# Kernel tuning notes

Measured on AMD Instinct MI355X. Metric: run time of the kernel, lower is better.

The kernel has to match this reference:

```python
"""Hybrid streaming encoder trunk, one inference step, 4 interleaved layers.

Even layers use forgetting attention (FoX); odd layers use a multi-scale causal
pooling mixer (PoolFormer style). Every layer wraps its token mixer in a
macaron pair of half-step SwiGLU FFNs and ends with a gated per-layer input
embedding. Each of the four sub-layers uses DeepNorm post-normalisation:
x <- LayerNorm(ALPHA * x + sublayer(x)).

Inputs:
  x_prompt (BATCH, SEQ, D_MODEL): first SEQ frames of BATCH new streams.
  x_sample (DEC_BATCH, DEC_SEQ, D_MODEL): next frames of DEC_BATCH running streams.
  cache_fox_k / cache_fox_v (N_FOX, DEC_BATCH, PAST_LEN, N_HEADS, HEAD_DIM).
  cache_fox_logf (N_FOX, DEC_BATCH, PAST_LEN, N_HEADS): log forget value per cached row.
  state_pool (N_POOL, DEC_BATCH, POOL_STATE, D_MODEL): last 15 pooling-mixer input rows.
  p_prompt (DEPTH, BATCH, SEQ, PLE_DIM), p_sample (DEPTH, DEC_BATCH, DEC_SEQ, PLE_DIM).
  then the weights.

Returns the tuple
  (y_prompt (BATCH, SEQ, D_MODEL),
   y_sample (DEC_BATCH, DEC_SEQ, D_MODEL),
   new_fox_k_prompt (N_FOX, BATCH, SEQ, N_HEADS, HEAD_DIM),
   new_fox_v_prompt (N_FOX, BATCH, SEQ, N_HEADS, HEAD_DIM),
   new_fox_logf_prompt (N_FOX, BATCH, SEQ, N_HEADS),
   new_pool_prompt (N_POOL, BATCH, POOL_STATE, D_MODEL),
   new_fox_k_sample (N_FOX, DEC_BATCH, DEC_SEQ, N_HEADS, HEAD_DIM),
   new_fox_v_sample (N_FOX, DEC_BATCH, DEC_SEQ, N_HEADS, HEAD_DIM),
   new_fox_logf_sample (N_FOX, DEC_BATCH, DEC_SEQ, N_HEADS),
   new_pool_sample (N_POOL, DEC_BATCH, POOL_STATE, D_MODEL)).
"""
import functools
import jax, jax.numpy as jnp
from jax import lax

D_MODEL = 1024
BATCH = 4
SEQ = 8192
DEPTH = 4
DEC_BATCH = 32
DEC_SEQ = 16
PAST_LEN = 1024

N_MIXERS = 2
N_FOX = (DEPTH + 1) // 2
N_POOL = DEPTH // 2
N_HEADS = 16
HEAD_DIM = D_MODEL // N_HEADS
ATTN_SCALE = HEAD_DIM ** -0.5
Q_BLOCK = 128
D_FF = 2816
PLE_DIM = 256
POOL_WINDOWS = (2, 4, 8, 16)
N_POOL_GROUPS = len(POOL_WINDOWS)
POOL_GROUP = D_MODEL // N_POOL_GROUPS
POOL_STATE = max(POOL_WINDOWS) - 1
ALPHA = (2.0 * DEPTH) ** 0.25
BETA = (8.0 * DEPTH) ** -0.25
LN_EPS = 1e-5


def _layer_norm(x, g, b):
    xf = x.astype(jnp.float32)
    mu = jnp.mean(xf, axis=-1, keepdims=True)
    var = jnp.mean(jnp.square(xf - mu), axis=-1, keepdims=True)
    return ((xf - mu) * lax.rsqrt(var + LN_EPS) * g + b).astype(x.dtype)


def _post_norm(x, sub, g, b):
    return _layer_norm(ALPHA * x + sub, g, b)


def _swiglu(x, w_in, w_out):
    h = x @ w_in
    a, u = h[..., :D_FF], h[..., D_FF:]
    return (jax.nn.silu(a) * u) @ w_out


def _fox_project(x, w_in, b_f):
    B, T, _ = x.shape
    h = x @ w_in
    qkv = h[..., :3 * D_MODEL].reshape(B, T, 3, N_HEADS, HEAD_DIM)
    logf = jax.nn.log_sigmoid((h[..., 3 * D_MODEL:] + b_f).astype(jnp.float32))
    return qkv[:, :, 0], qkv[:, :, 1], qkv[:, :, 2], logf


def _fox_attend(q, f_q, pos_q, k, v, f_k, pos_k):
    s = jnp.einsum("bqhd,bkhd->bhqk", q, k).astype(jnp.float32) * ATTN_SCALE
    s = s + (f_q[..., :, None] - f_k[..., None, :])
    s = jnp.where(pos_k[None, :] <= pos_q[:, None], s, -jnp.inf)
    w = jax.nn.softmax(s, axis=-1).astype(v.dtype)
    return jnp.einsum("bhqk,bkhd->bqhd", w, v)


def _fox_prompt(x, w_in, b_f, w_o):
    B, S, _ = x.shape
    q, k, v, logf = _fox_project(x, w_in, b_f)
    F = jnp.cumsum(logf, axis=1).transpose(0, 2, 1)
    pos = jnp.arange(S)
    nb = S // Q_BLOCK
    q_blocks = q.reshape(B, nb, Q_BLOCK, N_HEADS, HEAD_DIM).transpose(1, 0, 2, 3, 4)
    f_blocks = F.reshape(B, N_HEADS, nb, Q_BLOCK).transpose(2, 0, 1, 3)
    p_blocks = pos.reshape(nb, Q_BLOCK)

    def one_block(args):
        qb, fb, pb = args
        return _fox_attend(qb, fb, pb, k, v, F, pos)

    o = lax.map(one_block, (q_blocks, f_blocks, p_blocks))
    o = o.transpose(1, 0, 2, 3, 4).reshape(B, S, D_MODEL)
    return o @ w_o, (k, v, logf)


def _fox_sample(x, cache_k, cache_v, cache_logf, w_in, b_f, w_o):
    B, T, _ = x.shape
    P = cache_k.shape[1]
    q, k, v, logf = _fox_project(x, w_in, b_f)
    logf_all = jnp.concatenate([cache_logf.astype(jnp.float32), logf], axis=1)
    F = jnp.cumsum(logf_all, axis=1).transpose(0, 2, 1)
    k_all = jnp.concatenate([cache_k, k.astype(cache_k.dtype)], axis=1)
    v_all = jnp.concatenate([cache_v, v.astype(cache_v.dtype)], axis=1)
    pos = jnp.arange(P + T)
    o = _fox_attend(q, F[:, :, P:], pos[P:], k_all, v_all, F, pos)
    return o.reshape(B, T, D_MODEL) @ w_o, (k, v, logf)


def _pool_mix(x_ext, n_hist, w_pool, scale):
    B, L, _ = x_ext.shape
    T = L - n_hist
    xf = x_ext.astype(jnp.float32)
    cs = jnp.concatenate([jnp.zeros((B, 1, D_MODEL), jnp.float32), jnp.cumsum(xf, axis=1)], axis=1)
    t = jnp.arange(n_hist, L)
    hi = cs[:, n_hist + 1:]
    groups = []
    for g, w in enumerate(POOL_WINDOWS):
        sl = slice(g * POOL_GROUP, (g + 1) * POOL_GROUP)
        lo_idx = jnp.maximum(t + 1 - w, 0)
        lo = jnp.take(cs[..., sl], lo_idx, axis=1)
        cnt = (t + 1 - lo_idx).astype(jnp.float32)
        groups.append((hi[..., sl] - lo) / cnt[None, :, None])
    pooled = jnp.concatenate(groups, axis=-1) - xf[:, n_hist:]
    pooled = pooled.reshape(B, T, N_POOL_GROUPS, POOL_GROUP).astype(x_ext.dtype)
    y = jnp.einsum("btgc,gcd->btgd", pooled, w_pool).reshape(B, T, D_MODEL)
    return y * scale


def _pool_prompt(x, w_pool, scale):
    return _pool_mix(x, 0, w_pool, scale), (x[:, -POOL_STATE:],)


def _pool_sample(x, state, w_pool, scale):
    ext = jnp.concatenate([state, x.astype(state.dtype)], axis=1)
    return _pool_mix(ext, POOL_STATE, w_pool, scale), (ext[:, -POOL_STATE:],)


def _layer(x, p_i, i, mixer, ln_g, ln_b, ffn_w_in, ffn_w_out, ple_w_proj, ple_w_gate, ple_b_gate):
    x = _post_norm(x, 0.5 * _swiglu(x, ffn_w_in[i, 0], ffn_w_out[i, 0]), ln_g[i, 0], ln_b[i, 0])
    m, state = mixer(x)
    x = _post_norm(x, m, ln_g[i, 1], ln_b[i, 1])
    x = _post_norm(x, 0.5 * _swiglu(x, ffn_w_in[i, 1], ffn_w_out[i, 1]), ln_g[i, 2], ln_b[i, 2])
    gate = jax.nn.sigmoid(x @ ple_w_gate[i] + ple_b_gate[i])
    x = _post_norm(x, (p_i @ ple_w_proj[i]) * gate, ln_g[i, 3], ln_b[i, 3])
    return x, state


def setup_inputs(seed: int = 0) -> dict:
    key = jax.random.key(seed)
    ks = jax.random.split(key, 24)
    f32 = jnp.float32
    nrm = lambda k, shape, s: jax.random.normal(k, shape, f32) * s
    b_f_base = jnp.linspace(1.0, 5.0, N_HEADS, dtype=f32)
    return {
        "x_prompt": nrm(ks[0], (BATCH, SEQ, D_MODEL), 1.0),
        "x_sample": nrm(ks[1], (DEC_BATCH, DEC_SEQ, D_MODEL), 1.0),
        "cache_fox_k": nrm(ks[2], (N_FOX, DEC_BATCH, PAST_LEN, N_HEADS, HEAD_DIM), 1.0),
        "cache_fox_v": nrm(ks[3], (N_FOX, DEC_BATCH, PAST_LEN, N_HEADS, HEAD_DIM), 1.0),
        "cache_fox_logf": jax.nn.log_sigmoid(3.0 + nrm(ks[4], (N_FOX, DEC_BATCH, PAST_LEN, N_HEADS), 1.0)),
        "state_pool": nrm(ks[5], (N_POOL, DEC_BATCH, POOL_STATE, D_MODEL), 1.0),
        "p_prompt": nrm(ks[6], (DEPTH, BATCH, SEQ, PLE_DIM), 1.0),
        "p_sample": nrm(ks[7], (DEPTH, DEC_BATCH, DEC_SEQ, PLE_DIM), 1.0),
        "ln_g": 1.0 + nrm(ks[8], (DEPTH, 4, D_MODEL), 0.02),
        "ln_b": nrm(ks[9], (DEPTH, 4, D_MODEL), 0.02),
        "ffn_w_in": nrm(ks[10], (DEPTH, 2, D_MODEL, 2 * D_FF), D_MODEL ** -0.5),
        "ffn_w_out": nrm(ks[11], (DEPTH, 2, D_FF, D_MODEL), BETA * D_FF ** -0.5),
        "fox_w_in": jnp.concatenate([
            nrm(ks[12], (N_FOX, D_MODEL, 3 * D_MODEL), D_MODEL ** -0.5),
            nrm(ks[13], (N_FOX, D_MODEL, N_HEADS), 0.5 * D_MODEL ** -0.5)], axis=-1),
        "fox_b_f": b_f_base[None, :] + nrm(ks[14], (N_FOX, N_HEADS), 0.1),
        "fox_w_o": nrm(ks[15], (N_FOX, D_MODEL, D_MODEL), BETA * D_MODEL ** -0.5),
        "pool_w": nrm(ks[16], (N_POOL, N_POOL_GROUPS, POOL_GROUP, POOL_GROUP), BETA * POOL_GROUP ** -0.5),
        "pool_scale": 1.0 + nrm(ks[17], (N_POOL, D_MODEL), 0.02),
        "ple_w_proj": nrm(ks[18], (DEPTH, PLE_DIM, D_MODEL), BETA * PLE_DIM ** -0.5),
        "ple_w_gate": nrm(ks[19], (DEPTH, D_MODEL, D_MODEL), D_MODEL ** -0.5),
        "ple_b_gate": nrm(ks[20], (DEPTH, D_MODEL), 0.02),
    }


def reference(x_prompt, x_sample, cache_fox_k, cache_fox_v, cache_fox_logf, state_pool,
              p_prompt, p_sample, ln_g, ln_b, ffn_w_in, ffn_w_out, fox_w_in, fox_b_f, fox_w_o,
              pool_w, pool_scale, ple_w_proj, ple_w_gate, ple_b_gate):
    shared = dict(ln_g=ln_g, ln_b=ln_b, ffn_w_in=ffn_w_in, ffn_w_out=ffn_w_out,
                  ple_w_proj=ple_w_proj, ple_w_gate=ple_w_gate, ple_b_gate=ple_b_gate)
    yp, ys = x_prompt, x_sample
    kp, vp, fp, poolp = [], [], [], []
    ksm, vsm, fsm, pools = [], [], [], []
    for i in range(DEPTH):
        j = i // N_MIXERS
        if i % N_MIXERS == 0:
            mix_p = functools.partial(_fox_prompt, w_in=fox_w_in[j], b_f=fox_b_f[j], w_o=fox_w_o[j])
            mix_s = functools.partial(_fox_sample, cache_k=cache_fox_k[j], cache_v=cache_fox_v[j],
                                      cache_logf=cache_fox_logf[j], w_in=fox_w_in[j],
                                      b_f=fox_b_f[j], w_o=fox_w_o[j])
            yp, (k1, v1, f1) = _layer(yp, p_prompt[i], i, mix_p, **shared)
            ys, (k2, v2, f2) = _layer(ys, p_sample[i], i, mix_s, **shared)
            kp.append(k1); vp.append(v1); fp.append(f1)
            ksm.append(k2); vsm.append(v2); fsm.append(f2)
        else:
            mix_p = functools.partial(_pool_prompt, w_pool=pool_w[j], scale=pool_scale[j])
            mix_s = functools.partial(_pool_sample, state=state_pool[j], w_pool=pool_w[j], scale=pool_scale[j])
            yp, (s1,) = _layer(yp, p_prompt[i], i, mix_p, **shared)
            ys, (s2,) = _layer(ys, p_sample[i], i, mix_s, **shared)
            poolp.append(s1); pools.append(s2)
    return (yp, ys, jnp.stack(kp), jnp.stack(vp), jnp.stack(fp), jnp.stack(poolp),
            jnp.stack(ksm), jnp.stack(vsm), jnp.stack(fsm), jnp.stack(pools))
```

## Files before the change

kernel.hip:

```cpp
#include <hip/hip_runtime.h>
#include <hip/hip_bf16.h>
#include <cstdio>
#include <cstdint>
#include <cmath>

constexpr int D = 1024, NB = 4, SEQ = 8192, DEPTH = 4, DECB = 32, DECS = 16, PAST = 1024, NH = 16, HD = 64, DFF = 2816, PLE = 256;
constexpr int MP = NB * SEQ;
constexpr int MS = DECB * DECS;
constexpr int M = MP + MS;
constexpr float LN_EPS = 1e-5f;
constexpr float ALPHA = 1.6817928305074292f;
constexpr float LOG2E = 1.4426950408889634f;
constexpr float C2 = 0.125f * 1.4426950408889634f;

__device__ __forceinline__ float xadd16(float x) { auto r = __builtin_amdgcn_permlane16_swap(__float_as_uint(x), __float_as_uint(x), false, false); return __uint_as_float(r[0]) + __uint_as_float(r[1]); }
__device__ __forceinline__ float xadd32(float x) { auto r = __builtin_amdgcn_permlane32_swap(__float_as_uint(x), __float_as_uint(x), false, false); return __uint_as_float(r[0]) + __uint_as_float(r[1]); }
__device__ __forceinline__ float xmax16(float x) { auto r = __builtin_amdgcn_permlane16_swap(__float_as_uint(x), __float_as_uint(x), false, false); return fmaxf(__uint_as_float(r[0]), __uint_as_float(r[1])); }
__device__ __forceinline__ float xmax32(float x) { auto r = __builtin_amdgcn_permlane32_swap(__float_as_uint(x), __float_as_uint(x), false, false); return fmaxf(__uint_as_float(r[0]), __uint_as_float(r[1])); }
__device__ __forceinline__ float bperm(float v, int src_lane) { return __uint_as_float((unsigned)__builtin_amdgcn_ds_bpermute(src_lane << 2, (int)__float_as_uint(v))); }

typedef _Float16 h16x2 __attribute__((ext_vector_type(2)));
typedef _Float16 h16x8 __attribute__((ext_vector_type(8)));
#ifndef Z_MODE
#define Z_MODE 1
// ... 421 lines not shown
    for(int ks=0;ks<4;++ks){
      asm volatile("ds_read_b64_tr_b16 %0,%1 offset:%c2":"=&v"(lo[ks]):"v"(vb),"i"(d0*4096+ks*1024):"memory");
      asm volatile("ds_read_b64_tr_b16 %0,%1 offset:%c2":"=&v"(hi[ks]):"v"(vb),"i"(d0*4096+ks*1024+512):"memory");}
    asm volatile("s_waitcnt lgkmcnt(0)":::"memory");SBAR();
    #define PK(k) (bf16x8){lo[k][0],lo[k][1],lo[k][2],lo[k][3],hi[k][0],hi[k][1],hi[k][2],hi[k][3]}
    o[d0]=__builtin_amdgcn_mfma_f32_32x32x16_bf16(pa0,PK(0),o[d0],0,0,0);
    o[d0]=__builtin_amdgcn_mfma_f32_32x32x16_bf16(pa1,PK(1),o[d0],0,0,0);
    o[d0]=__builtin_amdgcn_mfma_f32_32x32x16_bf16(pa2,PK(2),o[d0],0,0,0);
    o[d0]=__builtin_amdgcn_mfma_f32_32x32x16_bf16(pa3,PK(3),o[d0],0,0,0);
    #undef PK
  }
}
typedef __attribute__((address_space(3))) const f32x4a* lds_f4ptr;
__device__ __forceinline__ void pre(f32x16&p0,f32x16&p1,lds_cptr gl,int t,int hi,float c0){
  const lds_cptr gt=gl+(64*t+4*hi)*4;
  #pragma unroll
  for(int a=0;a<4;++a){ const f32x4a g0=*(lds_f4ptr)(gt+a*32), g1=*(lds_f4ptr)(gt+128+a*32);
    #pragma unroll
    for(int i=0;i<4;++i){p0[4*a+i]=c0-g0[i];p1[4*a+i]=c0-g1[i];} }
}
#ifndef ATTN_STORE16
#define ATTN_STORE16(p,v) (*(u32x4*)(p)=(v))
#endif
template<int THRL> __device__ __forceinline__ void attn_unit(int b,int h,int qb,const bf16*Q,const bf16*__restrict__ K,const bf16*__restrict__ V,bf16*O,const float*__restrict__ Gbh,char*shm,const int tid,const float skip,unsigned*qctr,volatile __attribute__((address_space(3))) unsigned*tknext){
  const int lane=tid&63,r32=lane&31,hi=lane>>5; const int wid=__builtin_amdgcn_readfirstlane(tid>>6);
  const long rowbase=(long)b*SEQ; const int q0=qb*QB;
  const bf16*Qw=Q+(rowbase+q0+wid*QBLK)*DM+h*D;
  const unsigned lds0=(unsigned)(uintptr_t)shm;
  float*wsf=(float*)(shm+LDS_WS)+wid*64;
  const lds_cptr shm3=(lds_cptr)shm;
  __attribute__((address_space(3))) float* gw=(__attribute__((address_space(3))) float*)(shm3+LDS_G);
  unsigned nxt_=0u; if(qctr&&tid==0)nxt_=__hip_atomic_fetch_add(qctr,1u,__ATOMIC_RELAXED,__HIP_MEMORY_SCOPE_AGENT);
  for(int i=tid*4;i<q0+QB;i+=NW*64*4) *(__attribute__((address_space(3))) f32x4a*)(gw+i)=*(const f32x4a*)(Gbh+i);
  const float gq=Gbh[q0+wid*QBLK+r32];
  asm volatile("s_waitcnt vmcnt(0) lgkmcnt(0)":::"memory");
  if(qctr&&tid==0)tknext[0]=nxt_;
  asm volatile("s_waitcnt lgkmcnt(0)\n\ts_barrier":::"memory");
  int t0;
  { const int NT0=(q0+QB)/KVBLK; const float gtop=gw[q0];
    int T=lane; const float g1=gw[64*(T<NT0?T:NT0-1)+63]; const bool sk1=(T<NT0)&&(gtop-g1<-skip);
    T+=64; const float g2=gw[64*(T<NT0?T:NT0-1)+63]; const bool sk2=(T<NT0)&&(gtop-g2<-skip);
    t0=(__popcll(__ballot(sk1))+__popcll(__ballot(sk2)))&~1; if(t0>NT0-4)t0=NT0-4; t0=__builtin_amdgcn_readfirstlane(t0); }
  const bf16*Kh=K+(rowbase+(long)t0*KVBLK)*DM+h*D,*Vh=V+(rowbase+(long)t0*KVBLK)*DM+h*D;
  const lds_cptr gl=shm3+LDS_G+t0*KVBLK*4;
  const bf16*ksrc=Kh+(long)lane*DM+wid*8;
  const bf16*vsrc=Vh+(long)(16*(wid&3)+(lane>>2))*DM+(wid>>2)*32+(lane&3)*8;
  const unsigned kdst=lds0+LDS_K+wid*1024, vdst=lds0+LDS_V+wid*1024;
  #define DMA_K(t,slot) glds16(ksrc+(long)(t)*KVBLK*DM,(unsigned)__builtin_amdgcn_readfirstlane(kdst+(slot)))
  #define DMA_V(t,slot) glds16(vsrc+(long)(t)*KVBLK*DM,(unsigned)__builtin_amdgcn_readfirstlane(vdst+(slot)))
  const int vb0=(int)(lds0+LDS_V)+((lane>>4)&1)*32+(lane&3)*8+(4*hi+((lane&15)>>2))*64;
  const char*Kbase=shm+LDS_K; bf16x8 kf[8];
  const lds_cptr kp0=shm3+LDS_K+hi*1024+r32*16; const lds_cptr vp0=shm3+LDS_V+((lane>>4)&1)*32+(lane&3)*8+(4*hi+((lane&15)>>2))*64;
  const int NT=(q0+QB)/KVBLK-t0;
  DMA_K(0,0);DMA_V(0,0);DMA_K(1,SLOTB);
  bf16x8 qr[4];
  #pragma unroll
  for(int d0=0;d0<4;++d0)qr[d0]=*reinterpret_cast<const bf16x8*>(&Qw[(long)r32*DM+d0*16+hi*8]);
  float mhat=0.f,l_reg=0.f;f32x16 o[2];o[0]=f32x16{};o[1]=f32x16{};
  const int qrel=wid*QBLK+r32;
  #define CMASK(P0,P1,t) do{int jb_=(t)-(NT-4); if(jb_>=0&&wid<2*jb_+2)cmask(P0,P1,jb_,qrel,hi);}while(0)
  bool resc=false;
  #define START(P0,P1) do{ const float rm=rowmax(P0,P1); resc=false; \
    { const float dl=rm; mhat=fadd_s(mhat,dl); \
      _Pragma("unroll") for(int r=0;r<16;++r){P0[r]=fsub_s(P0[r],dl);P1[r]=fsub_s(P1[r],dl);} } \
    _Pragma("unroll") for(int r=0;r<16;++r)P0[r]=__builtin_amdgcn_exp2f(P0[r]); }while(0)
  #define RESC() do{ if(resc){ asm volatile("s_waitcnt lgkmcnt(0)":::"memory"); \
      _Pragma("unroll") for(int d_=0;d_<2;++d_) _Pragma("unroll") for(int r=0;r<16;++r)o[d_][r]*=wsf[crow(r,hi)]; } }while(0)
  f32x16 pA0,pA1,pB0,pB1;
  int sl_prev=0,sl_cur=0,sl_next=SLOTB;
  #define ROT() do{sl_prev=sl_cur;sl_cur=sl_next;sl_next=(sl_next==(NSLOT-1)*SLOTB)?0:sl_next+SLOTB;}while(0)
  DMA_K(2,2*SLOTB);
  WAIT_BAR(3);
  pre(pA0,pA1,gl,0,hi,gq);
  qkt(pA0,pA1,Kbase,qr,r32,hi);asm volatile("s_nop 15\n\ts_nop 7":"+v"(pA0),"+v"(pA1));
  CMASK(pA0,pA1,0);
  START(pA0,pA1);
  _Pragma("unroll") for(int r=0;r<16;++r)pA1[r]=__builtin_amdgcn_exp2f(pA1[r]);
  WAIT_BAR(0);
  DMA_K(3,0);DMA_V(1,SLOTB);
  ROT();
  kload8(kf,kp0+sl_cur);
  WAIT_BAR(2);
  s16x4 vlo[8],vhi[8]; u32x4 pw0,pw1,pw2,pw3;
  #define PKW(P,B) cvtpk_s(P[B],P[B+1])
  #define PAF(k) __builtin_bit_cast(bf16x8,pw##k)
  #define VFR(i) (bf16x8){vlo[i][0],vlo[i][1],vlo[i][2],vlo[i][3],vhi[i][0],vhi[i][1],vhi[i][2],vhi[i][3]}
  #define PIN(x) asm volatile("":"+v"(x))
  #define MX3(a,b,c) __builtin_fmaxf(__builtin_fmaxf((a),(b)),(c))
  #define GAPA(MF,A0,A1,A2,A3,W0,W1,PW) do{ MF; sacc+=A0; sacc+=A1; sacc+=A2; sacc+=A3; PIN(sacc); W0; W1; PIN(PW); SBAR(); }while(0)
  #define EX(v) __builtin_amdgcn_exp2f(v)
  #define GAPB(MF,X,B) do{ MF; X[B]=EX(X[B]); X[B+1]=EX(X[B+1]); X[B+2]=EX(X[B+2]); X[B+3]=EX(X[B+3]); PIN(X); SBAR(); }while(0)
  #define VRD(i) do{ vlo[i]=vtr(vp_+(((i)>>2)*4096+((i)&3)*1024)); vhi[i]=vtr(vp_+(((i)>>2)*4096+((i)&3)*1024+512)); }while(0)
  #define KRD(G,j) do{ if(G){ kload2(kf,kp0+sl_next,j); SBAR(); } }while(0)
  #define STEP(C0,C1,P0,P1,t,GK,GV,GL) do{ SBAR(); \
    pre(C0,C1,gl,(t),hi,gq-mhat); SBAR(); \
// ... 76 lines not shown
  #undef DMA_V
  #undef CMASK
  #undef START
  #undef RESC
  #undef ROT
}
constexpr int ATTN_LDS_BYTES=LDS_BYTES;
struct AttnUnit { int bh; int qb; };
struct StaticOrder {
  int vcu;
  __device__ __forceinline__ explicit StaticOrder(int grid,int block):vcu((block%8)*(grid/8)+block/8){}
  __device__ __forceinline__ bool next(int i,AttnUnit&u)const{ if(i>=8)return false; const int s=vcu&7,k=i&3; u.bh=(vcu>>3)+32*(i>>2); u.qb=(k==0)?s:(k==1)?15-s:(k==2)?16+s:31-s; return true; }
};
#undef SBAR
#undef WAIT_BAR
}

constexpr int NWAVES = 8;
#ifndef MK_PER_PHASE
#define MK_PER_PHASE 0
#endif
constexpr size_t MiB = 1u << 20;
constexpr size_t WS_CTL = 0, CTL_ZERO_BYTES = 64 * 1024;
constexpr size_t WS_VEC = 1 * MiB;
constexpr size_t WS_WFIN = 2 * MiB;
constexpr size_t WS_WFOUT = WS_WFIN + 88 * MiB;
constexpr size_t WS_WQKV = WS_WFOUT + 44 * MiB;
constexpr size_t WS_WGATE = WS_WQKV + 12 * MiB;
constexpr size_t WS_WWO = WS_WGATE + 1 * MiB;
constexpr size_t WS_WPOOL = WS_WWO + 4 * MiB;
constexpr size_t WS_WPROJ = WS_WPOOL + 1 * MiB;
constexpr size_t WS_WGW = WS_WPROJ + 2 * MiB;
constexpr size_t WS_Z = WS_WGW + 8 * MiB;
constexpr size_t WS_ZB0 = WS_Z + 130 * MiB, WS_ZB1 = WS_ZB0 + 65 * MiB;
constexpr size_t WS_ST0 = WS_ZB1 + 65 * MiB, WS_ST1 = WS_ST0 + 9 * MiB;
constexpr size_t WS_R = WS_ST1 + 9 * MiB;
constexpr size_t WS_PB = WS_R + 195 * MiB;
constexpr size_t WS_G = WS_PB + 65 * MiB;
constexpr size_t WS_END = WS_G + 2 * MiB;
static_assert(WS_Z == 162 * MiB && WS_END == 702 * MiB, "d_ws map");
static_assert((size_t)M * D * 4 <= 130 * MiB && (size_t)M * D * 2 <= 65 * MiB && (size_t)M * 64 * 4 <= 9 * MiB && (size_t)M * DFF * 2 <= 195 * MiB && (size_t)4 * M * PLE * 2 <= 65 * MiB, "d_ws sizes");
constexpr int V_ONES = 0, V_ZEROS = 1024, V_FIN = 2048, V_QKV = V_FIN + 8 * 11264, V_GATE = V_QKV + 2 * 6144, V_GW = V_GATE + 64, V_END = V_GW + 4 * 2048;
static_assert(V_END * 4 <= (int)MiB, "vector region");
constexpr size_t O_YP = 0, O_YS = (size_t)MP * D, O_KP = O_YS + (size_t)MS * D, O_VP = O_KP + 2ull * MP * D, O_FP = O_VP + 2ull * MP * D, O_PP = O_FP + 2ull * MP * NH,
                 O_KS = O_PP + 2ull * NB * 15 * D, O_VS = O_KS + 2ull * MS * D, O_FS = O_VS + 2ull * MS * D, O_PS = O_FS + 2ull * MS * NH, O_END = O_PS + 2ull * DECB * 15 * D;
static_assert(O_END == 172564480ull, "output size");
// ... 132 lines not shown
        if (u.pm == ppm) continue;
        ppm = u.pm;
        if (S.first_same_pm(i, u.pm) != i) continue;
        const int r = F.tid >> 1, h = F.tid & 1;
        const f32x4* p = (const f32x4*)(st + ((size_t)(u.pm * 256 + r) * 64 + h * 32));
        float s = 0.f, q = 0.f;
#pragma unroll
        for (int k = 0; k < 8; ++k) { const f32x4 a = p[k]; s += a[0] + a[2]; q += a[1] + a[3]; }
        const float s2 = bperm(s, F.lane ^ 1), q2 = bperm(q, F.lane ^ 1);
        const float st_ = h ? s2 + s : s + s2, qt_ = h ? q2 + q : q + q2;
        const float mu = st_ * (1.0f / 1024.0f), var = fmaxf(qt_ * (1.0f / 1024.0f) - mu * mu, 0.f);
        if (h == 0) T[i * 256 + r] = (f32x2){mu, 1.0f / sqrtf(var + LN_EPS)};
    }
    __syncthreads();
}

template <class Sched> struct StatsHook { static constexpr bool REAL = true; const Frame& F; const Sched& S; const float* st; __device__ __forceinline__ void operator()() const { stats_to_lds(F, S, st); } };

__device__ __forceinline__ void tr_item(const float* src, int ldsrc, int c0, int K, bf16* dst, const float* g, const float* b, float* gWo, float* bWo, const float* extra, int nvalid, LAS float* scr, int lane, bool f16 = false, int kb = 0, int ke = -1) {
    if (ke < 0) ke = K;
    float gs[4] = {0.f, 0.f, 0.f, 0.f}, bs[4] = {0.f, 0.f, 0.f, 0.f};
    const int c = lane & 7, nb = lane >> 3, nn = lane & 31;
    const float* sp = src + (size_t)(kb + (lane >> 5)) * ldsrc + c0 + nn;
    float cur0[32], cur1[32];
#define TR_LOAD(buf, kk) do { const float* sp_ = sp + (size_t)((kk) - kb) * ldsrc; \
        _Pragma("unroll") for (int i = 0; i < 32; ++i) { buf[i] = (nn < nvalid) ? __builtin_nontemporal_load(sp_) : 0.f; sp_ += 2 * (size_t)ldsrc; asm volatile("" : "+v"(sp_)); } } while (0)
#define TR_STEP(buf, k0) do { \
        _Pragma("unroll") for (int i = 0; i < 32; ++i) scr[(2 * i + (lane >> 5)) * 33 + nn] = buf[i]; \
        if ((k0) + 128 < ke) TR_LOAD(buf, (k0) + 128);               \
        float gk[8], bk[8]; \
        _Pragma("unroll") for (int e = 0; e < 8; ++e) { gk[e] = g ? g[(k0) + 8 * c + e] : 1.0f; bk[e] = b ? b[(k0) + 8 * c + e] : 0.f; } \
        LDS_WAIT(); asm volatile("" ::: "memory"); \
        _Pragma("unroll") for (int j = 0; j < 4; ++j) { const int n = nb + 8 * j; const LAS float* s = scr + (8 * c) * 33 + n; \
            unsigned r[8]; \
            _Pragma("unroll") for (int e = 0; e < 8; ++e) { const float w = s[e * 33]; if (f16) { const _Float16 h = (_Float16)(w * gk[e]); r[e] = __builtin_bit_cast(unsigned short, h); gs[j] += (float)h; } else { r[e] = f2bf(w * gk[e]); gs[j] += bf2f(r[e]); } bs[j] += bk[e] * w; } \
            v4u o; o.x = r[0] | (r[1] << 16); o.y = r[2] | (r[3] << 16); o.z = r[4] | (r[5] << 16); o.w = r[6] | (r[7] << 16); \
            if (n < nvalid) *(GAS v4u*)(dst + (size_t)n * K + (k0) + 8 * c) = o; } \
        LDS_WAIT(); asm volatile("" ::: "memory"); } while (0)
    TR_LOAD(cur0, kb);
    if (kb + 64 < ke) TR_LOAD(cur1, kb + 64);
    for (int k0 = kb; k0 < ke; k0 += 128) {
        TR_STEP(cur0, k0);
        if (k0 + 64 < ke) TR_STEP(cur1, k0 + 64);
    }
#undef TR_LOAD
#undef TR_STEP
    if (gWo) {
#pragma unroll
        for (int j = 0; j < 4; ++j) { float a = gs[j], bb = bs[j];
            a += bperm(a, lane ^ 1); a += bperm(a, lane ^ 2); a += bperm(a, lane ^ 4); bb += bperm(bb, lane ^ 1); bb += bperm(bb, lane ^ 2); bb += bperm(bb, lane ^ 4);
            const int n = nb + 8 * j; if (c == 0 && n < nvalid) { gWo[n] = a; bWo[n] = bb + (extra ? extra[n] : 0.f); } }
    }
}
__device__ __forceinline__ void p0_prologue(Frame& F) {
    LAS float* scr = (LAS float*)(F.lds + RING_OFF + F.wave * 16384);
    const int gw = F.wave * F.G + F.vcu, NGW = F.G * NWAVES;
    constexpr int I_FOUT = 8 * 32 * 4, I_FIN = 8 * 176, I_QKV = 2 * 96, I_WO = 2 * 32, I_GW = 4 * 32, I_PROJ = 4 * 32, I_POOL = 2 * 4 * 8, I_GATE = 2;
    constexpr int NITEMS = I_FOUT + I_FIN + I_QKV + I_WO + I_GW + I_PROJ + I_POOL + I_GATE;
    for (int it = gw; it < NITEMS; it += NGW) {
        int r = it;
        if (r < I_FOUT) { const int f = r / 128, nb = (r % 128) >> 2, kq = r & 3;
            tr_item(F.w_fout + (size_t)f * DFF * D, D, nb * 32, DFF, (bf16*)(F.ws + WS_WFOUT) + (size_t)f * D * DFF + (size_t)nb * 32 * DFF, nullptr, nullptr, nullptr, nullptr, nullptr, 32, scr, F.lane, false, kq * 704, kq * 704 + 704); continue; } r -= I_FOUT;
        if (r < I_FIN) { const int f = r / 176, nb = r % 176, n0 = nb * 32, i = f >> 1, s = f & 1, kin = 4 * i + 2 * s;
            const int pn = n0 >> 8, w = n0 & 255, c0 = (w < 128 ? 0 : DFF) + pn * 128 + (w & 127);
            tr_item(F.w_fin + (size_t)f * D * 2 * DFF, 2 * DFF, c0, D, (bf16*)(F.ws + WS_WFIN) + (size_t)f * 2 * DFF * D + (size_t)n0 * D, kin == 0 ? nullptr : ln_gk(F, kin), kin == 0 ? nullptr : ln_bk(F, kin),
                    F.vec + V_FIN + f * 11264 + n0, F.vec + V_FIN + f * 11264 + 5632 + n0, nullptr, 32, scr, F.lane, !ZBF_E); continue; } r -= I_FIN;
        if (r < I_QKV) { const int j = r / 96, nb = r % 96, n0 = nb * 32, kin = 8 * j + 1;
            tr_item(F.w_fox + (size_t)j * D * 3088, 3088, n0, D, (bf16*)(F.ws + WS_WQKV) + (size_t)j * 3072 * D + (size_t)n0 * D, ln_gk(F, kin), ln_bk(F, kin),
                    F.vec + V_QKV + j * 6144 + n0, F.vec + V_QKV + j * 6144 + 3072 + n0, nullptr, 32, scr, F.lane, !ZBF_O); continue; } r -= I_QKV;
// ... 20 lines not shown
#pragma unroll 1
    for (int i = 0; i < DEPTH; ++i) {
        CVT_STREAM(F.p_p + (size_t)i * MP * PLE, F.PB + (size_t)i * M * PLE, (size_t)MP * PLE, pk2);
        CVT_STREAM(F.p_s + (size_t)i * MS * PLE, F.PB + ((size_t)i * M + MP) * PLE, (size_t)MS * PLE, pk2);
    }
#undef CVT_STREAM
    { const f32x4 idv = {0.f, 32.0f * (1.0f - LN_EPS), 0.f, 32.0f * (1.0f - LN_EPS)}; float* st0 = stk(F, 0);
      for (size_t e = gt * 4; e < (size_t)M * 64; e += GT_ * 4) *(GAS f32x4*)(st0 + e) = idv; }
    if (gw == 0) { for (int e = F.lane; e < 1024; e += 64) { F.vec[V_ONES + e] = 1.0f; F.vec[V_ZEROS + e] = 0.f; } }
}

__device__ __forceinline__ void ln_row_out(const Frame& F, int k, int m, float* dst) {
    float mu, rs; row_stats_full(stk(F, k), m, mu, rs);
    const GAS v2u* zi = (const GAS v2u*)(zbk(F, k) + (size_t)m * D) + F.lane; const GAS f32x4* gi = (const GAS f32x4*)ln_gk(F, k) + F.lane; const GAS f32x4* bi = (const GAS f32x4*)ln_bk(F, k) + F.lane;
    GAS f32x4* o = (GAS f32x4*)dst + F.lane;
#pragma unroll
    for (int j = 0; j < 4; ++j) { const v2u w = zi[64 * j]; const f32x2g lo_ = upz<ZBF_O>(w.x), hi_ = upz<ZBF_O>(w.y); const f32x4 zv = {lo_.x, lo_.y, hi_.x, hi_.y};
        __builtin_nontemporal_store((zv - mu) * rs * gi[64 * j] + bi[64 * j], (f32x4*)(o + 64 * j)); }
}
__device__ __forceinline__ void gate_proj(const Frame& F, int j, int kin) {
    const int gw = F.vcu * NWAVES + F.wave, NGW = F.G * NWAVES, n16 = F.lane & 15, quad = F.lane >> 4;
    const bf16* A = zbk(F, kin); const bf16* W = (const bf16*)(F.ws + WS_WGATE) + (size_t)j * 16 * D;
    const float gWh = F.vec[V_GATE + j * 32 + n16], bWh = F.vec[V_GATE + j * 32 + 16 + n16];
    for (int it = gw; it < M / 16; it += NGW) {
        const int r0 = it * 16;
        f32x4 acc = {0.f, 0.f, 0.f, 0.f};
        const bf16* ap = A + (size_t)(r0 + n16) * D + 8 * quad; const bf16* wp = W + (size_t)n16 * D + 8 * quad;
#pragma unroll 8
        for (int s = 0; s < 32; ++s) { const bf16x8 a = *(const bf16x8*)(ap + 32 * s), b = *(const bf16x8*)(wp + 32 * s); acc = ZBF_O ? __builtin_amdgcn_mfma_f32_16x16x32_bf16(a, b, acc, 0, 0, 0) : __builtin_amdgcn_mfma_f32_16x16x32_f16(__builtin_bit_cast(h16x8, a), __builtin_bit_cast(h16x8, b), acc, 0, 0, 0); }
        float mu = 0.f, rs = 1.f; if (F.lane < 16) row_stats_full(stk(F, kin), r0 + F.lane, mu, rs);
#pragma unroll
        for (int e = 0; e < 4; ++e) { const int rr = 4 * quad + e; const float m_ = bperm(mu, rr), r_ = bperm(rs, rr);
            const float zl = r_ * (acc[e] - m_ * gWh) + bWh;
            const float t_ = __builtin_amdgcn_exp2f(-LOG2E * fabsf(zl));
            const float l1p = (t_ < 0.03f) ? t_ * (1.0f - t_ * (0.5f - t_ * (0.33333334f - 0.25f * t_))) : __builtin_amdgcn_logf(1.0f + t_) * 0.6931471805599453f;
            const float lf = fminf(zl, 0.f) - l1p;
            const int row = r0 + rr;
            float* o = (row < MP) ? F.out + O_FP + ((size_t)j * MP + row) * NH + n16 : F.out + O_FS + ((size_t)j * MS + (row - MP)) * NH + n16;
            *o = lf; }
    }
}
__device__ __forceinline__ void fox_scan(const Frame& F, int j) {
    if (F.bx >= NB * NH) return;
    const int bh = F.bx, b = bh >> 4, h = bh & 15, t0 = F.tid * 16;
    const float* lf = F.out + O_FP + ((size_t)j * MP + (size_t)b * SEQ + t0) * NH + h;
    LAS float* wt = (LAS float*)(F.lds + RING_OFF);
    float v[16]; float run = 0.f;
#pragma unroll
    for (int i = 0; i < 16; ++i) v[i] = lf[(size_t)i * NH];
#pragma unroll
    for (int i = 0; i < 16; ++i) { run += v[i]; v[i] = run; }
    const float incl = wave_incl_scan(run, F.lane);
    if (F.lane == 63) wt[F.wave] = incl;
    __syncthreads();
    float base = incl - run;
#pragma unroll
    for (int w = 0; w < NWAVES; ++w) if (w < F.wave) base += wt[w];
    float* g = F.GT + (size_t)bh * SEQ + t0;
#pragma unroll
    for (int i = 0; i < 4; ++i) *(GAS f32x4*)(g + 4 * i) = (f32x4){(base + v[4 * i]) * LOG2E, (base + v[4 * i + 1]) * LOG2E, (base + v[4 * i + 2]) * LOG2E, (base + v[4 * i + 3]) * LOG2E};
    __syncthreads();
}
__device__ __forceinline__ void sample_attn_item(const Frame& F, int j, int b, int h) {
    const int n16 = F.lane & 15, quad = F.lane >> 4;
    const float* ck = F.ck + ((size_t)(j * DECB + b) * PAST) * D + h * HD; const float* cv = F.cv + ((size_t)(j * DECB + b) * PAST) * D + h * HD;
    const float* clf = F.clf + ((size_t)(j * DECB + b) * PAST) * NH + h;
    const float* kn = F.out + O_KS + ((size_t)j * MS + b * DECS) * D + h * HD; const float* vn = F.out + O_VS + ((size_t)j * MS + b * DECS) * D + h * HD;
    const float* lfn = F.out + O_FS + ((size_t)j * MS + b * DECS) * NH + h;
    bf16* qo = F.R + (size_t)(MP + b * DECS) * D + h * HD;
    LAS float* Fs = (LAS float*)(F.lds + RING_OFF); LAS float* Wm = Fs + 1088; LAS float* Wl = Wm + 128; LAS float* Wo = (LAS float*)(F.lds + RING_OFF + 8192);
    if (F.wave == 0) {
        float v[17]; float run = 0.f;
#pragma unroll
        for (int e = 0; e < 17; ++e) { const int idx = F.lane * 17 + e; float x = 0.f; if (idx < PAST) x = clf[(size_t)idx * NH]; else if (idx < PAST + DECS) x = lfn[(size_t)(idx - PAST) * NH]; v[e] = x; run += x; }
        float acc = wave_incl_scan(run, F.lane) - run;
#pragma unroll
        for (int e = 0; e < 17; ++e) { const int idx = F.lane * 17 + e; acc += v[e]; if (idx < PAST + DECS) Fs[idx] = acc * LOG2E; }
    }
    __syncthreads();
    bf16x8 qf[2];
#pragma unroll
    for (int s = 0; s < 2; ++s) qf[s] = *(const bf16x8*)(qo + (size_t)n16 * D + 32 * s + 8 * quad);
    const float gq = Fs[PAST + n16];
// ... 316 lines not shown
    volatile LAS unsigned* MISC = (volatile LAS unsigned*)(B.lds + MISC_OFF);
    B.wave = __builtin_amdgcn_readfirstlane((int)threadIdx.x >> 6);
    B.G = gridDim.x;
    for (int u = threadIdx.x; u < (STAT_OFF - LDSCTL_OFF) / 4; u += NWAVES * 64) ((LAS unsigned*)(B.lds + LDSCTL_OFF))[u] = 0u;
    __syncthreads();
    XcdBarrier bar; bar.bar = (unsigned*)(args.ws + WS_CTL) + CW_BAR; bar.x = 0; bar.st = nullptr;
    if (!MK_PER_PHASE) bar = xcd_barrier_post((unsigned*)(args.ws + WS_CTL) + CW_BAR, MISC + 8);
    const int lo = args.ph_lo, hi = args.ph_hi;
#define IN(k) (lo <= (k) && (k) < hi)
#define RUN(kind) for (int r_ = 0; r_ < ((PROBE_DUP == (kind)) ? 2 : 1); ++r_)
#define SEAM() do { if (!MK_PER_PHASE) xcd_barrier(bar); } while (0)

    if (IN(0)) { RUN(8) { Frame F = mkframe(B); p0_prologue(F); } SEAM(); }
    for (int i = 0; i < DEPTH; ++i) {
        const int pb = 1 + 10 * i;
        if (IN(pb + 0)) { if (PROBE_DUP == 11) { const Frame F = mkframe(B); ph_ffn_in(F, i, 0, F.G > 0); } RUN(1) { { const Frame F = mkframe(B); ps_ffn_in(F, i, 0, 0); } { const Frame F = mkframe(B); ph_ffn_in(F, i, 0); } { const Frame F = mkframe(B); ps_ffn_in(F, i, 0, 1); } } SEAM(); }
        if (IN(pb + 1)) { if (PROBE_DUP == 12) { const Frame F = mkframe(B); ph_ffn_out(F, i, 0, F.G > 0); } RUN(2) { { const Frame F = mkframe(B); ps_ffn_out(F, i, 0, 0); } { const Frame F = mkframe(B); ph_ffn_out(F, i, 0); } { const Frame F = mkframe(B); ps_ffn_out(F, i, 0, 1); } } SEAM(); }
        if ((i & 1) == 0) {
            const int j = i >> 1, kin = 4 * i + 1;
            if (IN(pb + 2)) { RUN(3) { { const Frame F = mkframe(B); ps_qkv(F, i, 0); } { const Frame F = mkframe(B); ph_qkv(F, i); } { const Frame F = mkframe(B); ps_qkv(F, i, 1); } { const Frame F = mkframe(B); gate_proj(F, j, kin); } } SEAM(); }
            if (IN(pb + 3)) { RUN(9) { const Frame F = mkframe(B); fox_scan(F, j); } SEAM(); }
            if (IN(pb + 4)) {
                volatile LAS unsigned* tk = MISC + 16;
                for (int pass_ = ((PROBE_DUP == 14) ? 0 : 1); pass_ < 2; ++pass_) {
                bool have = false; int slot = 0;
                for (;;) {
                    const Frame F = mkframe(B);
                    gu32* qctr = (gu32*)(F.ws + WS_CTL) + CW_QUEUE + 64 * (j + 2 * (1 - pass_));
                    if (!have) { if (F.tid == 0) tk[slot] = __hip_atomic_fetch_add(qctr, 1u, RLX_AGENT); __syncthreads(); }
                    const int n = (int)tk[slot];
                    if (n >= NB * NH * 32 + DECB * NH) break;
                    const int grp = n / 5, rem = n - 5 * grp;
                    if (rem < 4) {
                        const int pu = 4 * grp + rem;
                        const int hh = 15 - (pu >> 7), r = pu & 127, qb = 31 - (r >> 2), b = r & 3, bh = b * NH + hh;
                        const float* Gbh = F.GT + (size_t)bh * SEQ;
                        const attn_body::bf16* Qb = (const attn_body::bf16*)F.R; const attn_body::bf16* Kb = Qb + (size_t)M * D; const attn_body::bf16* Vb = Kb + (size_t)M * D;
                        attn_body::attn_unit<16>(b, hh, qb, Qb, Kb, Vb, pass_ ? (attn_body::bf16*)F.R : (attn_body::bf16*)zbk(F, kin + 1), Gbh, (char*)lds + RING_OFF, F.tid, FOX_SKIP, (unsigned*)qctr, tk + (slot ^ 1));
                        have = true;
                    } else { if (pass_) sample_attn_item(F, j, grp >> 4, grp & 15); have = false; }
                    slot ^= 1;
                }
                }
                SEAM();
            }
            if (IN(pb + 5)) { RUN(4) { { const Frame F = mkframe(B); ps_oproj(F, i, 0); } { const Frame F = mkframe(B); ph_oproj(F, i); } { const Frame F = mkframe(B); ps_oproj(F, i, 1); } } SEAM(); }
        } else {
            if (IN(pb + 3)) { RUN(6) { { const Frame F = mkframe(B); pool_own(F, i >> 1, 4 * i + 1); } { const Frame F = mkframe(B); ps_poolgemm(F, i, 0); } { const Frame F = mkframe(B); ph_poolgemm(F, i); } { const Frame F = mkframe(B); ps_poolgemm(F, i, 1); } } SEAM(); }
        }
        if (IN(pb + 6)) { if (PROBE_DUP == 11) { const Frame F = mkframe(B); ph_ffn_in(F, i, 1, F.G > 0); } RUN(1) { { const Frame F = mkframe(B); ps_ffn_in(F, i, 1, 0); } { const Frame F = mkframe(B); ph_ffn_in(F, i, 1); } { const Frame F = mkframe(B); ps_ffn_in(F, i, 1, 1); } } SEAM(); }
        if (IN(pb + 7)) { if (PROBE_DUP == 12) { const Frame F = mkframe(B); ph_ffn_out(F, i, 1, F.G > 0); } RUN(2) { { const Frame F = mkframe(B); ps_ffn_out(F, i, 1, 0); } { const Frame F = mkframe(B); ph_ffn_out(F, i, 1); } { const Frame F = mkframe(B); ps_ffn_out(F, i, 1, 1); } } SEAM(); }
        if (IN(pb + 8)) { RUN(7) { { const Frame F = mkframe(B); ps_ple_a(F, i, 0); } { const Frame F = mkframe(B); ps_ple_b(F, i, 0); } { const Frame F = mkframe(B); ph_ple_a(F, i); } { const Frame F = mkframe(B); ph_ple_b(F, i); } { const Frame F = mkframe(B); ps_ple_a(F, i, 1); } { const Frame F = mkframe(B); ps_ple_b(F, i, 1); } } SEAM(); }
    }
    if (IN(41)) RUN(10) {
        const Frame F = mkframe(B);
        const int gw = F.vcu * NWAVES + F.wave, NGW = F.G * NWAVES;
        for (int m = gw; m < M; m += 2 * NGW) {
            const int m2 = m + NGW; const bool two = m2 < M;
            float mu1, rs1, mu2 = 0.f, rs2 = 1.f; row_stats_full(stk(F, 16), m, mu1, rs1); if (two) row_stats_full(stk(F, 16), m2, mu2, rs2);
            const GAS v2u* z1 = (const GAS v2u*)(zbk(F, 16) + (size_t)m * D) + F.lane; const GAS v2u* z2 = (const GAS v2u*)(zbk(F, 16) + (size_t)(two ? m2 : m) * D) + F.lane;
            const GAS f32x4* gi = (const GAS f32x4*)ln_gk(F, 16) + F.lane; const GAS f32x4* bi = (const GAS f32x4*)ln_bk(F, 16) + F.lane;
// ... 43 lines not shown
```

Measured before the change: 7.019 ms.

## Precompute FoX skip start tile in scan, overlap gate loads, pair gate-proj rows

The per-unit start tile for skipping fully forgotten key blocks is now computed once in the forget-gate scan, written to workspace, and loaded into LDS before the attention loop. This removes the gate-prefix ballot from each attention unit. It also lets the unit issue its first K/V DMAs before the gate-table staging and barrier. Separately, the gate projection processes two 16-row tiles per iteration sharing the weight loads and hoists the row stats, and the weight transpose loop drops its double-buffered register prefetch in favor of a single buffer. These changes add workspace and LDS traffic and a serial per-qb count loop in the scan.

```diff
diff --git a/kernel.hip b/kernel.hip
--- a/kernel.hip
+++ b/kernel.hip
@@ -467,7 +467,7 @@
 #ifndef ATTN_STORE16
 #define ATTN_STORE16(p,v) (*(u32x4*)(p)=(v))
 #endif
-template<int THRL> __device__ __forceinline__ void attn_unit(int b,int h,int qb,const bf16*Q,const bf16*__restrict__ K,const bf16*__restrict__ V,bf16*O,const float*__restrict__ Gbh,char*shm,const int tid,const float skip,unsigned*qctr,volatile __attribute__((address_space(3))) unsigned*tknext){
+template<int THRL> __device__ __forceinline__ void attn_unit(int b,int h,int qb,const bf16*Q,const bf16*__restrict__ K,const bf16*__restrict__ V,bf16*O,const float*__restrict__ Gbh,char*shm,const int tid,const int t0in,unsigned*qctr,volatile __attribute__((address_space(3))) unsigned*tknext){
   const int lane=tid&63,r32=lane&31,hi=lane>>5; const int wid=__builtin_amdgcn_readfirstlane(tid>>6);
   const long rowbase=(long)b*SEQ; const int q0=qb*QB;
   const bf16*Qw=Q+(rowbase+q0+wid*QBLK)*DM+h*D;
@@ -476,16 +476,7 @@
   const lds_cptr shm3=(lds_cptr)shm;
   __attribute__((address_space(3))) float* gw=(__attribute__((address_space(3))) float*)(shm3+LDS_G);
   unsigned nxt_=0u; if(qctr&&tid==0)nxt_=__hip_atomic_fetch_add(qctr,1u,__ATOMIC_RELAXED,__HIP_MEMORY_SCOPE_AGENT);
-  for(int i=tid*4;i<q0+QB;i+=NW*64*4) *(__attribute__((address_space(3))) f32x4a*)(gw+i)=*(const f32x4a*)(Gbh+i);
-  const float gq=Gbh[q0+wid*QBLK+r32];
-  asm volatile("s_waitcnt vmcnt(0) lgkmcnt(0)":::"memory");
-  if(qctr&&tid==0)tknext[0]=nxt_;
-  asm volatile("s_waitcnt lgkmcnt(0)\n\ts_barrier":::"memory");
-  int t0;
-  { const int NT0=(q0+QB)/KVBLK; const float gtop=gw[q0];
-    int T=lane; const float g1=gw[64*(T<NT0?T:NT0-1)+63]; const bool sk1=(T<NT0)&&(gtop-g1<-skip);
-    T+=64; const float g2=gw[64*(T<NT0?T:NT0-1)+63]; const bool sk2=(T<NT0)&&(gtop-g2<-skip);
-    t0=(__popcll(__ballot(sk1))+__popcll(__ballot(sk2)))&~1; if(t0>NT0-4)t0=NT0-4; t0=__builtin_amdgcn_readfirstlane(t0); }
+  const int t0=t0in;
   const bf16*Kh=K+(rowbase+(long)t0*KVBLK)*DM+h*D,*Vh=V+(rowbase+(long)t0*KVBLK)*DM+h*D;
   const lds_cptr gl=shm3+LDS_G+t0*KVBLK*4;
   const bf16*ksrc=Kh+(long)lane*DM+wid*8;
@@ -498,6 +489,8 @@
   const lds_cptr kp0=shm3+LDS_K+hi*1024+r32*16; const lds_cptr vp0=shm3+LDS_V+((lane>>4)&1)*32+(lane&3)*8+(4*hi+((lane&15)>>2))*64;
   const int NT=(q0+QB)/KVBLK-t0;
   DMA_K(0,0);DMA_V(0,0);DMA_K(1,SLOTB);
+  for(int i=tid*4;i<q0+QB;i+=NW*64*4) *(__attribute__((address_space(3))) f32x4a*)(gw+i)=*(const f32x4a*)(Gbh+i);
+  const float gq=Gbh[q0+wid*QBLK+r32];
   bf16x8 qr[4];
   #pragma unroll
   for(int d0=0;d0<4;++d0)qr[d0]=*reinterpret_cast<const bf16x8*>(&Qw[(long)r32*DM+d0*16+hi*8]);
@@ -514,8 +507,10 @@
   f32x16 pA0,pA1,pB0,pB1;
   int sl_prev=0,sl_cur=0,sl_next=SLOTB;
   #define ROT() do{sl_prev=sl_cur;sl_cur=sl_next;sl_next=(sl_next==(NSLOT-1)*SLOTB)?0:sl_next+SLOTB;}while(0)
+  asm volatile("s_waitcnt vmcnt(0) lgkmcnt(0)":::"memory");
+  if(qctr&&tid==0)tknext[0]=nxt_;
+  asm volatile("s_waitcnt lgkmcnt(0)\n\ts_barrier":::"memory");
   DMA_K(2,2*SLOTB);
-  WAIT_BAR(3);
   pre(pA0,pA1,gl,0,hi,gq);
   qkt(pA0,pA1,Kbase,qr,r32,hi);asm volatile("s_nop 15\n\ts_nop 7":"+v"(pA0),"+v"(pA1));
   CMASK(pA0,pA1,0);
@@ -638,6 +633,7 @@
 #endif
 constexpr size_t MiB = 1u << 20;
 constexpr size_t WS_CTL = 0, CTL_ZERO_BYTES = 64 * 1024;
+constexpr size_t WS_T0 = 256 * 1024;
 constexpr size_t WS_VEC = 1 * MiB;
 constexpr size_t WS_WFIN = 2 * MiB;
 constexpr size_t WS_WFOUT = WS_WFIN + 88 * MiB;
@@ -816,29 +812,30 @@
     float gs[4] = {0.f, 0.f, 0.f, 0.f}, bs[4] = {0.f, 0.f, 0.f, 0.f};
     const int c = lane & 7, nb = lane >> 3, nn = lane & 31;
     const float* sp = src + (size_t)(kb + (lane >> 5)) * ldsrc + c0 + nn;
-    float cur0[32], cur1[32];
-#define TR_LOAD(buf, kk) do { const float* sp_ = sp + (size_t)((kk) - kb) * ldsrc; \
-        _Pragma("unroll") for (int i = 0; i < 32; ++i) { buf[i] = (nn < nvalid) ? __builtin_nontemporal_load(sp_) : 0.f; sp_ += 2 * (size_t)ldsrc; asm volatile("" : "+v"(sp_)); } } while (0)
-#define TR_STEP(buf, k0) do { \
-        _Pragma("unroll") for (int i = 0; i < 32; ++i) scr[(2 * i + (lane >> 5)) * 33 + nn] = buf[i]; \
-        if ((k0) + 128 < ke) TR_LOAD(buf, (k0) + 128);               \
-        float gk[8], bk[8]; \
-        _Pragma("unroll") for (int e = 0; e < 8; ++e) { gk[e] = g ? g[(k0) + 8 * c + e] : 1.0f; bk[e] = b ? b[(k0) + 8 * c + e] : 0.f; } \
-        LDS_WAIT(); asm volatile("" ::: "memory"); \
-        _Pragma("unroll") for (int j = 0; j < 4; ++j) { const int n = nb + 8 * j; const LAS float* s = scr + (8 * c) * 33 + n; \
-            unsigned r[8]; \
-            _Pragma("unroll") for (int e = 0; e < 8; ++e) { const float w = s[e * 33]; if (f16) { const _Float16 h = (_Float16)(w * gk[e]); r[e] = __builtin_bit_cast(unsigned short, h); gs[j] += (float)h; } else { r[e] = f2bf(w * gk[e]); gs[j] += bf2f(r[e]); } bs[j] += bk[e] * w; } \
-            v4u o; o.x = r[0] | (r[1] << 16); o.y = r[2] | (r[3] << 16); o.z = r[4] | (r[5] << 16); o.w = r[6] | (r[7] << 16); \
-            if (n < nvalid) *(GAS v4u*)(dst + (size_t)n * K + (k0) + 8 * c) = o; } \
-        LDS_WAIT(); asm volatile("" ::: "memory"); } while (0)
-    TR_LOAD(cur0, kb);
-    if (kb + 64 < ke) TR_LOAD(cur1, kb + 64);
-    for (int k0 = kb; k0 < ke; k0 += 128) {
-        TR_STEP(cur0, k0);
-        if (k0 + 64 < ke) TR_STEP(cur1, k0 + 64);
-    }
-#undef TR_LOAD
-#undef TR_STEP
+    float cur[32];
+#pragma unroll
+    for (int i = 0; i < 32; ++i) cur[i] = (nn < nvalid) ? __builtin_nontemporal_load(sp + (size_t)(2 * i) * ldsrc) : 0.f;
+    for (int k0 = kb; k0 < ke; k0 += 64) {
+#pragma unroll
+        for (int i = 0; i < 32; ++i) scr[(2 * i + (lane >> 5)) * 33 + nn] = cur[i];
+        if (k0 + 64 < ke) {
+            const float* spn = sp + (size_t)(k0 + 64 - kb) * ldsrc;
+#pragma unroll
+            for (int i = 0; i < 32; ++i) cur[i] = (nn < nvalid) ? __builtin_nontemporal_load(spn + (size_t)(2 * i) * ldsrc) : 0.f;
+        }
+        float gk[8], bk[8];
+#pragma unroll
+        for (int e = 0; e < 8; ++e) { gk[e] = g ? g[k0 + 8 * c + e] : 1.0f; bk[e] = b ? b[k0 + 8 * c + e] : 0.f; }
+        LDS_WAIT(); asm volatile("" ::: "memory");
+#pragma unroll
+        for (int j = 0; j < 4; ++j) { const int n = nb + 8 * j; const LAS float* s = scr + (8 * c) * 33 + n;
+            unsigned r[8];
+#pragma unroll
+            for (int e = 0; e < 8; ++e) { const float w = s[e * 33]; if (f16) { const _Float16 h = (_Float16)(w * gk[e]); r[e] = __builtin_bit_cast(unsigned short, h); gs[j] += (float)h; } else { r[e] = f2bf(w * gk[e]); gs[j] += bf2f(r[e]); } bs[j] += bk[e] * w; }
+            v4u o; o.x = r[0] | (r[1] << 16); o.y = r[2] | (r[3] << 16); o.z = r[4] | (r[5] << 16); o.w = r[6] | (r[7] << 16);
+            if (n < nvalid) *(GAS v4u*)(dst + (size_t)n * K + k0 + 8 * c) = o; }
+        LDS_WAIT(); asm volatile("" ::: "memory");
+    }
     if (gWo) {
 #pragma unroll
         for (int j = 0; j < 4; ++j) { float a = gs[j], bb = bs[j];
@@ -905,22 +902,34 @@
     const int gw = F.vcu * NWAVES + F.wave, NGW = F.G * NWAVES, n16 = F.lane & 15, quad = F.lane >> 4;
     const bf16* A = zbk(F, kin); const bf16* W = (const bf16*)(F.ws + WS_WGATE) + (size_t)j * 16 * D;
     const float gWh = F.vec[V_GATE + j * 32 + n16], bWh = F.vec[V_GATE + j * 32 + 16 + n16];
-    for (int it = gw; it < M / 16; it += NGW) {
-        const int r0 = it * 16;
-        f32x4 acc = {0.f, 0.f, 0.f, 0.f};
-        const bf16* ap = A + (size_t)(r0 + n16) * D + 8 * quad; const bf16* wp = W + (size_t)n16 * D + 8 * quad;
+    for (int it = gw; it < M / 16; it += 2 * NGW) {
+        const int it2 = it + NGW; const bool two = it2 < M / 16;
+        const int r0 = it * 16, r1 = (two ? it2 : it) * 16;
+        float mu0 = 0.f, rs0 = 1.f, mu1 = 0.f, rs1 = 1.f;
+        if (F.lane < 16) { row_stats_full(stk(F, kin), r0 + F.lane, mu0, rs0); if (two) row_stats_full(stk(F, kin), r1 + F.lane, mu1, rs1); }
+        f32x4 acc0 = {0.f, 0.f, 0.f, 0.f}, acc1 = {0.f, 0.f, 0.f, 0.f};
+        const bf16* ap0 = A + (size_t)(r0 + n16) * D + 8 * quad; const bf16* ap1 = A + (size_t)(r1 + n16) * D + 8 * quad; const bf16* wp = W + (size_t)n16 * D + 8 * quad;
+#define GP_MMA(a_, b_, c_) (ZBF_O ? __builtin_amdgcn_mfma_f32_16x16x32_bf16(a_, b_, c_, 0, 0, 0) : __builtin_amdgcn_mfma_f32_16x16x32_f16(__builtin_bit_cast(h16x8, a_), __builtin_bit_cast(h16x8, b_), c_, 0, 0, 0))
+        if (two) {
 #pragma unroll 8
-        for (int s = 0; s < 32; ++s) { const bf16x8 a = *(const bf16x8*)(ap + 32 * s), b = *(const bf16x8*)(wp + 32 * s); acc = ZBF_O ? __builtin_amdgcn_mfma_f32_16x16x32_bf16(a, b, acc, 0, 0, 0) : __builtin_amdgcn_mfma_f32_16x16x32_f16(__builtin_bit_cast(h16x8, a), __builtin_bit_cast(h16x8, b), acc, 0, 0, 0); }
-        float mu = 0.f, rs = 1.f; if (F.lane < 16) row_stats_full(stk(F, kin), r0 + F.lane, mu, rs);
-#pragma unroll
-        for (int e = 0; e < 4; ++e) { const int rr = 4 * quad + e; const float m_ = bperm(mu, rr), r_ = bperm(rs, rr);
-            const float zl = r_ * (acc[e] - m_ * gWh) + bWh;
-            const float t_ = __builtin_amdgcn_exp2f(-LOG2E * fabsf(zl));
-            const float l1p = (t_ < 0.03f) ? t_ * (1.0f - t_ * (0.5f - t_ * (0.33333334f - 0.25f * t_))) : __builtin_amdgcn_logf(1.0f + t_) * 0.6931471805599453f;
-            const float lf = fminf(zl, 0.f) - l1p;
-            const int row = r0 + rr;
-            float* o = (row < MP) ? F.out + O_FP + ((size_t)j * MP + row) * NH + n16 : F.out + O_FS + ((size_t)j * MS + (row - MP)) * NH + n16;
-            *o = lf; }
+            for (int s = 0; s < 32; ++s) { const bf16x8 a0 = *(const bf16x8*)(ap0 + 32 * s), a1 = *(const bf16x8*)(ap1 + 32 * s), b = *(const bf16x8*)(wp + 32 * s); acc0 = GP_MMA(a0, b, acc0); acc1 = GP_MMA(a1, b, acc1); }
+        } else {
+#pragma unroll 16
+            for (int s = 0; s < 32; ++s) { const bf16x8 a0 = *(const bf16x8*)(ap0 + 32 * s), b = *(const bf16x8*)(wp + 32 * s); acc0 = GP_MMA(a0, b, acc0); }
+        }
+#undef GP_MMA
+        for (int blk = 0; blk < (two ? 2 : 1); ++blk) {
+            const f32x4 acc = blk ? acc1 : acc0; const float mu = blk ? mu1 : mu0, rs = blk ? rs1 : rs0; const int rb = blk ? r1 : r0;
+#pragma unroll
+            for (int e = 0; e < 4; ++e) { const int rr = 4 * quad + e; const float m_ = bperm(mu, rr), r_ = bperm(rs, rr);
+                const float zl = r_ * (acc[e] - m_ * gWh) + bWh;
+                const float t_ = __builtin_amdgcn_exp2f(-LOG2E * fabsf(zl));
+                const float l1p = (t_ < 0.03f) ? t_ * (1.0f - t_ * (0.5f - t_ * (0.33333334f - 0.25f * t_))) : __builtin_amdgcn_logf(1.0f + t_) * 0.6931471805599453f;
+                const float lf = fminf(zl, 0.f) - l1p;
+                const int row = rb + rr;
+                float* o = (row < MP) ? F.out + O_FP + ((size_t)j * MP + row) * NH + n16 : F.out + O_FS + ((size_t)j * MS + (row - MP)) * NH + n16;
+                *o = lf; }
+        }
     }
 }
 __device__ __forceinline__ void fox_scan(const Frame& F, int j) {
@@ -942,6 +951,14 @@
     float* g = F.GT + (size_t)bh * SEQ + t0;
 #pragma unroll
     for (int i = 0; i < 4; ++i) *(GAS f32x4*)(g + 4 * i) = (f32x4){(base + v[4 * i]) * LOG2E, (base + v[4 * i + 1]) * LOG2E, (base + v[4 * i + 2]) * LOG2E, (base + v[4 * i + 3]) * LOG2E};
+    LAS float* ge = wt + 64; LAS float* gtp = wt + 192;
+    if ((F.tid & 3) == 3) ge[F.tid >> 2] = (base + v[15]) * LOG2E;
+    if ((F.tid & 15) == 0) gtp[F.tid >> 4] = (base + v[0]) * LOG2E;
+    __syncthreads();
+    if (F.tid < 32) { const int qb = F.tid, NT0 = 4 * qb + 4; const float gtop = gtp[qb]; int cnt = 0;
+        for (int T = 0; T < NT0; ++T) cnt += (gtop - ge[T] < -FOX_SKIP) ? 1 : 0;
+        int t0 = cnt & ~1; if (t0 > NT0 - 4) t0 = NT0 - 4;
+        ((GAS int*)(F.ws + WS_T0))[(j * 64 + bh) * 32 + qb] = t0; }
     __syncthreads();
 }
 __device__ __forceinline__ void sample_attn_item(const Frame& F, int j, int b, int h) {
@@ -1304,6 +1321,9 @@
             if (IN(pb + 3)) { RUN(9) { const Frame F = mkframe(B); fox_scan(F, j); } SEAM(); }
             if (IN(pb + 4)) {
                 volatile LAS unsigned* tk = MISC + 16;
+                volatile LAS int* T0l = (volatile LAS int*)(B.lds + STAT_OFF);
+                { const Frame F = mkframe(B); const GAS int* tg = (const GAS int*)(F.ws + WS_T0) + j * 2048; for (int e = F.tid; e < 2048; e += NWAVES * 64) T0l[e] = tg[e]; }
+                __syncthreads();
                 for (int pass_ = ((PROBE_DUP == 14) ? 0 : 1); pass_ < 2; ++pass_) {
                 bool have = false; int slot = 0;
                 for (;;) {
@@ -1318,7 +1338,7 @@
                         const int hh = 15 - (pu >> 7), r = pu & 127, qb = 31 - (r >> 2), b = r & 3, bh = b * NH + hh;
                         const float* Gbh = F.GT + (size_t)bh * SEQ;
                         const attn_body::bf16* Qb = (const attn_body::bf16*)F.R; const attn_body::bf16* Kb = Qb + (size_t)M * D; const attn_body::bf16* Vb = Kb + (size_t)M * D;
-                        attn_body::attn_unit<16>(b, hh, qb, Qb, Kb, Vb, pass_ ? (attn_body::bf16*)F.R : (attn_body::bf16*)zbk(F, kin + 1), Gbh, (char*)lds + RING_OFF, F.tid, FOX_SKIP, (unsigned*)qctr, tk + (slot ^ 1));
+                        attn_body::attn_unit<16>(b, hh, qb, Qb, Kb, Vb, pass_ ? (attn_body::bf16*)F.R : (attn_body::bf16*)zbk(F, kin + 1), Gbh, (char*)lds + RING_OFF, F.tid, __builtin_amdgcn_readfirstlane(T0l[bh * 32 + qb]), (unsigned*)qctr, tk + (slot ^ 1));
                         have = true;
                     } else { if (pass_) sample_attn_item(F, j, grp >> 4, grp & 15); have = false; }
                     slot ^= 1;
```

Result: no change. 6.974 ms (median of 3 runs) (-0.6%).
